# Kernel optimization log

Hardware: AMD Instinct MI355X
Metric: run time of the kernel (lower is better)

The kernel has to match this reference:

```python
"""One inference step of a 1-layer hybrid decoder trunk: parallel head groups (stick-breaking attention + gated linear attention) with adaLN conditioning, a squared-ReLU MLP and a final RMSNorm.

Inputs:
  x_prompt (BATCH, SEQ, D_MODEL), x_sample (DEC_BATCH, DEC_SEQ, D_MODEL)
  c_prompt (BATCH, D_MODEL), c_sample (DEC_BATCH, D_MODEL)  per-sequence conditioning
  cache_k, cache_v (DEPTH, N_PHYS, PAGE_SIZE, SB_HEADS, SB_HEAD_DIM)  paged stick-breaking K/V pool
  state_gla (DEPTH, DEC_BATCH, GLA_HEADS, GLA_KEY_DIM, GLA_VAL_DIM)  GLA recurrent state
  page_table (DEC_BATCH, N_PAGES) int32, N_PAGES = PAST_LEN // PAGE_SIZE
  weights (leading DEPTH axis per layer)
Returns the tuple:
  y_prompt (BATCH, SEQ, D_MODEL)
  y_sample (DEC_BATCH, DEC_SEQ, D_MODEL)
  k_prompt, v_prompt (DEPTH, BATCH, SEQ, SB_HEADS, SB_HEAD_DIM)   new K/V rows, positions 0..SEQ-1
  state_gla_prompt (DEPTH, BATCH, GLA_HEADS, GLA_KEY_DIM, GLA_VAL_DIM)   GLA state after SEQ tokens
  k_sample, v_sample (DEPTH, DEC_BATCH, DEC_SEQ, SB_HEADS, SB_HEAD_DIM)   new K/V rows, positions PAST_LEN..
  state_gla_sample (DEPTH, DEC_BATCH, GLA_HEADS, GLA_KEY_DIM, GLA_VAL_DIM)   GLA state after the new tokens
"""
import jax, jax.numpy as jnp
from jax import lax

D_MODEL = 1024
BATCH = 2
SEQ = 8192
DEPTH = 1
DEC_BATCH = 32
DEC_SEQ = 8
PAST_LEN = 8192
PAGE_SIZE = 128

SB_HEADS = 8
SB_HEAD_DIM = 64
SB_WIDTH = SB_HEADS * SB_HEAD_DIM
SB_BLOCK = 128
SB_BIAS_INIT = -6.0
GLA_HEADS = 4
GLA_KEY_DIM = 64
GLA_VAL_DIM = 128
GLA_QK_WIDTH = GLA_HEADS * GLA_KEY_DIM
GLA_V_WIDTH = GLA_HEADS * GLA_VAL_DIM
GLA_GATE_RANK = 16
GLA_GATE_TEMP = 16.0
GLA_CHUNK = 16
MIX_WIDTH = SB_WIDTH + GLA_V_WIDTH
D_FF = 4 * D_MODEL
NORM_EPS = 1e-6
IN_SPLITS = (SB_WIDTH, SB_WIDTH, SB_WIDTH, GLA_QK_WIDTH, GLA_QK_WIDTH, GLA_V_WIDTH, GLA_V_WIDTH, GLA_GATE_RANK)
IN_WIDTH = 3 * SB_WIDTH + 2 * GLA_QK_WIDTH + 2 * GLA_V_WIDTH + GLA_GATE_RANK


def rms_norm(x, gain):
    xf = x.astype(jnp.float32)
    y = xf * lax.rsqrt(jnp.mean(xf * xf, axis=-1, keepdims=True) + NORM_EPS)
    return (y * gain.astype(jnp.float32)).astype(x.dtype)


def split_columns(p):
    parts, start = [], 0
    for w in IN_SPLITS:
        parts.append(p[..., start:start + w])
        start += w
    return parts


def sb_block(q, k, v, q_pos, k_pos, bias):
    z = (jnp.einsum("bqhd,bkhd->bhqk", q, k).astype(jnp.float32) * (SB_HEAD_DIM ** -0.5)
         + bias.astype(jnp.float32)[None, :, None, None])
    causal = (k_pos[None, :] < q_pos[:, None])[None, None]
    log_stay = jnp.where(causal, jax.nn.log_sigmoid(-z), 0.0)
    log_after = lax.cumsum(log_stay, axis=3, reverse=True) - log_stay
    w = jnp.where(causal, jnp.exp(jax.nn.log_sigmoid(z) + log_after), 0.0)
    return jnp.einsum("bhqk,bkhd->bqhd", w.astype(v.dtype), v)


def stick_breaking_attention(q, k, v, q_offset, bias):
    B, Tq, H, Dh = q.shape
    Tk = k.shape[1]
    blk = SB_BLOCK if Tq % SB_BLOCK == 0 else Tq
    n = Tq // blk
    k_pos = jnp.arange(Tk, dtype=jnp.int32)
    q_pos = (q_offset + jnp.arange(Tq, dtype=jnp.int32)).reshape(n, blk)
    qb = q.reshape(B, n, blk, H, Dh).transpose(1, 0, 2, 3, 4)
    ob = lax.map(lambda a: sb_block(a[0], k, v, a[1], k_pos, bias), (qb, q_pos))
    return ob.transpose(1, 0, 2, 3, 4).reshape(B, Tq, H, Dh)


def gla_chunked(q, k, v, log_a, s0):
    B, T, H, DK = q.shape
    DV = v.shape[-1]
    C = GLA_CHUNK if T % GLA_CHUNK == 0 else T
    n = T // C

    def blocks(t):
        return t.astype(jnp.float32).reshape(B, n, C, H, t.shape[-1]).transpose(0, 3, 1, 2, 4)

    qc = blocks(q) * (DK ** -0.5)
    kc, vc, ac = blocks(k), blocks(v), blocks(log_a)
    b = jnp.cumsum(ac, axis=3)
    b_end = b[:, :, :, -1:, :]
    q_dec = qc * jnp.exp(b)
    k_inv = kc * jnp.exp(-b)
    tri = jnp.tril(jnp.ones((C, C), dtype=bool))
    scores = jnp.where(tri, jnp.einsum("bhncd,bhnsd->bhncs", q_dec, k_inv), 0.0)
    o_intra = jnp.einsum("bhncs,bhnsv->bhncv", scores, vc)
    ds = jnp.einsum("bhncd,bhncv->nbhdv", kc * jnp.exp(b_end - b), vc)
    decay = jnp.exp(b_end[:, :, :, 0, :]).transpose(2, 0, 1, 3)

    def step(s, inp):
        dec, d = inp
        return dec[..., None] * s + d, s

    s_final, s_start = lax.scan(step, s0.astype(jnp.float32), (decay, ds))
    o_inter = jnp.einsum("bhncd,nbhdv->bhncv", q_dec, s_start)
    o = (o_intra + o_inter).transpose(0, 2, 3, 1, 4).reshape(B, T, H, DV)
    return o.astype(v.dtype), s_final


def hybrid_layer(x, c, k_past, v_past, gla_s0, q_offset, w_ada, b_ada, g_mix, w_in, b_sb,
                 w_gla_gate, b_gla_gate, g_gla_out, w_out, g_ffn, w_up, w_down):
    B, T, _ = x.shape
    mod = jax.nn.silu(c) @ w_ada + b_ada
    sh1, sc1, ga1, sh2, sc2, ga2 = [m[:, None, :] for m in jnp.split(mod, 6, axis=-1)]
    h = rms_norm(x, g_mix) * (1.0 + sc1) + sh1
    q_sb, k_sb, v_sb, q_g, k_g, v_g, r_g, a_low = split_columns(h @ w_in)
    q_sb = q_sb.reshape(B, T, SB_HEADS, SB_HEAD_DIM)
    k_sb = k_sb.reshape(B, T, SB_HEADS, SB_HEAD_DIM)
    v_sb = v_sb.reshape(B, T, SB_HEADS, SB_HEAD_DIM)
    k_all = k_sb if k_past is None else jnp.concatenate([k_past, k_sb], axis=1)
    v_all = v_sb if v_past is None else jnp.concatenate([v_past, v_sb], axis=1)
    o_sb = stick_breaking_attention(q_sb, k_all, v_all, q_offset, b_sb).reshape(B, T, SB_WIDTH)
    log_a = jax.nn.log_sigmoid((a_low @ w_gla_gate + b_gla_gate).astype(jnp.float32)) / GLA_GATE_TEMP
    o_g, s_new = gla_chunked(q_g.reshape(B, T, GLA_HEADS, GLA_KEY_DIM),
                             k_g.reshape(B, T, GLA_HEADS, GLA_KEY_DIM),
                             v_g.reshape(B, T, GLA_HEADS, GLA_VAL_DIM),
                             log_a.reshape(B, T, GLA_HEADS, GLA_KEY_DIM), gla_s0)
    o_g = rms_norm(o_g, g_gla_out).reshape(B, T, GLA_V_WIDTH) * jax.nn.silu(r_g)
    x = x + ga1 * (jnp.concatenate([o_sb, o_g], axis=-1) @ w_out)
    h2 = rms_norm(x, g_ffn) * (1.0 + sc2) + sh2
    x = x + ga2 * (jnp.square(jax.nn.relu(h2 @ w_up)) @ w_down)
    return x, k_sb, v_sb, s_new


def setup_inputs(seed: int = 0) -> dict:
    key = jax.random.key(seed)
    ks = jax.random.split(key, 24)
    n_pages = PAST_LEN // PAGE_SIZE
    n_used = DEC_BATCH * n_pages
    n_phys = n_used + max(1, n_used // 4)
    f32 = jnp.float32
    nrm = lambda k, s, sc: jax.random.normal(k, s, f32) * sc
    perm = jax.random.permutation(ks[7], n_phys)[:n_used].astype(jnp.int32)
    return {
        "x_prompt": nrm(ks[0], (BATCH, SEQ, D_MODEL), 1.0),
        "x_sample": nrm(ks[1], (DEC_BATCH, DEC_SEQ, D_MODEL), 1.0),
        "c_prompt": nrm(ks[2], (BATCH, D_MODEL), 1.0),
        "c_sample": nrm(ks[3], (DEC_BATCH, D_MODEL), 1.0),
        "cache_k": nrm(ks[4], (DEPTH, n_phys, PAGE_SIZE, SB_HEADS, SB_HEAD_DIM), 1.0),
        "cache_v": nrm(ks[5], (DEPTH, n_phys, PAGE_SIZE, SB_HEADS, SB_HEAD_DIM), 1.0),
        "state_gla": nrm(ks[6], (DEPTH, DEC_BATCH, GLA_HEADS, GLA_KEY_DIM, GLA_VAL_DIM), 0.3),
        "page_table": perm.reshape(DEC_BATCH, n_pages),
        "w_ada": nrm(ks[8], (DEPTH, D_MODEL, 6 * D_MODEL), 0.5 * D_MODEL ** -0.5),
        "b_ada": nrm(ks[9], (DEPTH, 6 * D_MODEL), 0.01),
        "g_mix": 1.0 + nrm(ks[10], (DEPTH, D_MODEL), 0.02),
        "w_in": nrm(ks[11], (DEPTH, D_MODEL, IN_WIDTH), D_MODEL ** -0.5),
        "b_sb": SB_BIAS_INIT + nrm(ks[20], (DEPTH, SB_HEADS), 0.5),
        "w_gla_gate": nrm(ks[12], (DEPTH, GLA_GATE_RANK, GLA_QK_WIDTH), GLA_GATE_RANK ** -0.5),
        "b_gla_gate": nrm(ks[13], (DEPTH, GLA_QK_WIDTH), 0.01),
        "g_gla_out": 1.0 + nrm(ks[14], (DEPTH, GLA_VAL_DIM), 0.02),
        "w_out": nrm(ks[15], (DEPTH, MIX_WIDTH, D_MODEL), MIX_WIDTH ** -0.5),
        "g_ffn": 1.0 + nrm(ks[16], (DEPTH, D_MODEL), 0.02),
        "w_up": nrm(ks[17], (DEPTH, D_MODEL, D_FF), D_MODEL ** -0.5),
        "w_down": nrm(ks[18], (DEPTH, D_FF, D_MODEL), D_FF ** -0.5),
        "g_final": 1.0 + nrm(ks[19], (D_MODEL,), 0.02),
    }


def reference(x_prompt, x_sample, c_prompt, c_sample, cache_k, cache_v, state_gla, page_table,
              w_ada, b_ada, g_mix, w_in, b_sb, w_gla_gate, b_gla_gate, g_gla_out, w_out,
              g_ffn, w_up, w_down, g_final):
    n_dec = x_sample.shape[0]
    past_len = page_table.shape[1] * cache_k.shape[2]
    xp, xs = x_prompt, x_sample
    kp_l, vp_l, sp_l, ks_l, vs_l, ss_l = [], [], [], [], [], []
    for l in range(DEPTH):
        wl = (w_ada[l], b_ada[l], g_mix[l], w_in[l], b_sb[l], w_gla_gate[l], b_gla_gate[l],
              g_gla_out[l], w_out[l], g_ffn[l], w_up[l], w_down[l])
        s0 = jnp.zeros((xp.shape[0], GLA_HEADS, GLA_KEY_DIM, GLA_VAL_DIM), jnp.float32)
        xp, kp, vp, sp = hybrid_layer(xp, c_prompt, None, None, s0, 0, *wl)
        k_past = cache_k[l][page_table].reshape(n_dec, past_len, SB_HEADS, SB_HEAD_DIM)
        v_past = cache_v[l][page_table].reshape(n_dec, past_len, SB_HEADS, SB_HEAD_DIM)
        xs, kn, vn, sn = hybrid_layer(xs, c_sample, k_past, v_past, state_gla[l], past_len, *wl)
        kp_l.append(kp); vp_l.append(vp); sp_l.append(sp)
        ks_l.append(kn); vs_l.append(vn); ss_l.append(sn)
    y_prompt = rms_norm(xp, g_final)
    y_sample = rms_norm(xs, g_final)
    return (y_prompt, y_sample, jnp.stack(kp_l), jnp.stack(vp_l), jnp.stack(sp_l),
            jnp.stack(ks_l), jnp.stack(vs_l), jnp.stack(ss_l))
```

## Files before the change

### kernel.hip

```cpp
#include <hip/hip_runtime.h>
#include <hip/hip_bf16.h>
#include <cstdio>
#include <cstdint>
namespace pg8 {
#define PG8_LAS __attribute__((address_space(3)))
typedef unsigned short bf16_t;
typedef short bf16x8 __attribute__((ext_vector_type(8)));
typedef float f32x4 __attribute__((ext_vector_type(4)));
typedef unsigned u32x4 __attribute__((ext_vector_type(4)));
constexpr int BM = 256, BK = 64, HALF = 128, HTB = HALF * BK * 2  , STAGE_BYTES = 8 * HTB, NXCD = 8, WGM = 8;

__host__ __device__ __forceinline__ int lds_byte(int r, int c) { const int st = (r >> 4) * 2 + (c >> 5), rr = r & 15, cc = c & 31, ob = rr * 64 + cc * 2; return st * 1024 + (ob ^ (((ob >> 9) & 1) << 5)); }
__host__ __device__ __forceinline__ void stage_rc(int b, int& R, int& C) { const int st = b / 1024, sb = b % 1024, swz = sb ^ (((sb >> 9) & 1) << 5); R = (st >> 1) * 16 + swz / 64; C = (st & 1) * 32 + (swz % 64) / 2; }
__host__ __device__ __forceinline__ int perm32(int rho) { const int n = rho >> 4, i = rho & 15; return 8 * (i >> 2) + 4 * n + (i & 3); }

struct Unit { int pm, pn; };
struct Gemm { const bf16_t* A; const bf16_t* Bt; int M, N, K; };

struct StaticOrder {
    int nM, nN, nwg, G, c;
    __host__ __device__ void init(int M, int N, int G_, int c_) { nM = M / BM; nN = N / BM; nwg = nM * nN; G = G_; c = c_; }
    __host__ __device__ bool next(int i, Unit& u) const {
        const long L = (long)i * G + c; if (L >= nwg) return false;
        int wgid = (int)L; { const int q = nwg / NXCD, r = nwg % NXCD, xcd = wgid % NXCD, off = wgid / NXCD; wgid = (xcd < r ? xcd * (q + 1) : r * (q + 1) + (xcd - r) * q) + off; }
// ... 293 lines not shown
  #pragma unroll
  for(int r=0;r<16;++r){
    float e0=__builtin_amdgcn_exp2f(c0[r]), e1=__builtin_amdgcn_exp2f(c1[r]);
    if(MASK){ const int kv=64*jb+crow(r,hi); if(kv>=qrel)e0=0.f; if(kv+32>=qrel)e1=0.f; }
    c0[r]=1.f+e0; c1[r]=1.f+e1; }
  float P2[8],P3[8],T[8];
  #pragma unroll
  for(int c=0;c<4;++c){ P2[c]=c0[4*c]*c0[4*c+1]; P3[c]=P2[c]*c0[4*c+2]; T[c]=__builtin_amdgcn_rcpf(P3[c]*c0[4*c+3]);
                        P2[4+c]=c1[4*c]*c1[4*c+1]; P3[4+c]=P2[4+c]*c1[4*c+2]; T[4+c]=__builtin_amdgcn_rcpf(P3[4+c]*c1[4*c+3]); }
  float Tl[8],Th[8];
  #pragma unroll
  for(int c=0;c<8;++c){ auto rr=__builtin_amdgcn_permlane32_swap(__float_as_uint(T[c]),__float_as_uint(T[c]),false,false); Tl[c]=__uint_as_float(rr[0]); Th[c]=__uint_as_float(rr[1]); }
  float E=carry;
  float off[8];
  #pragma unroll
  for(int c=7;c>=0;--c){ off[c]=hi?E:E*Th[c]; E=E*(Tl[c]*Th[c]); }
  carry=E;
  #pragma unroll
  for(int c=0;c<4;++c){
    { const float g=T[c]*off[c], R1=c0[4*c]*g, R2=P2[c]*g, R3=P3[c]*g; c0[4*c]=R1-g; c0[4*c+1]=R2-R1; c0[4*c+2]=R3-R2; c0[4*c+3]=off[c]-R3; }
    { const float g=T[4+c]*off[4+c], R1=c1[4*c]*g, R2=P2[4+c]*g, R3=P3[4+c]*g; c1[4*c]=R1-g; c1[4*c+1]=R2-R1; c1[4*c+2]=R3-R2; c1[4*c+3]=off[4+c]-R3; } }
}
__device__ __forceinline__ void pv(f32x16*o,lds_cptr vp,const f32x16&w0,const f32x16&w1){
  u32x4 pw[4];
  #pragma unroll
  for(int k=0;k<2;++k)
    #pragma unroll
    for(int j=0;j<4;++j){ pw[k][j]=cvtpk_s(w0[8*k+2*j],w0[8*k+2*j+1]); pw[2+k][j]=cvtpk_s(w1[8*k+2*j],w1[8*k+2*j+1]); }
  #pragma unroll
  for(int d0=0;d0<2;++d0)
    #pragma unroll
    for(int ks=0;ks<4;++ks){ const s16x4 lo=vtr(vp+d0*4096+ks*1024), hh=vtr(vp+d0*4096+ks*1024+512);
      const bf16x8 vf={lo[0],lo[1],lo[2],lo[3],hh[0],hh[1],hh[2],hh[3]};
      o[d0]=SBA_MFMA(__builtin_bit_cast(bf16x8,pw[ks]),vf,o[d0]); }
}
__device__ __forceinline__ void attn_unit(int b,int h,int qb,const bf16*Q,const bf16*__restrict__ K,const bf16*__restrict__ V,bf16*O,char*shm,float bias2){
  int tid_=threadIdx.x; asm volatile("":"+v"(tid_)); const int tid=tid_,lane=tid&63,r32=lane&31,hi=lane>>5; const int wid=__builtin_amdgcn_readfirstlane(tid>>6);
  const long rowbase=(long)b*SEQ; const int q0=qb*QB;
  const bf16*Qw=Q+(rowbase+q0+wid*QBLK)*DM+h*D;
  const bf16*Kh=K+rowbase*DM+h*D,*Vh=V+rowbase*DM+h*D;
  const unsigned lds0=(unsigned)(uintptr_t)shm;
  const bf16*ksrc=Kh+(long)lane*DM+wid*8;
  const bf16*vsrc=Vh+(long)(16*(wid&3)+(lane>>2))*DM+(wid>>2)*32+(lane&3)*8;
  const unsigned kdst=lds0+LDS_K+wid*1024, vdst=lds0+LDS_V+wid*1024;
  const int NT=(q0+QB)/KVBLK;
  #define DMA_KV(s_,slot_) do{ const long t_=(long)(NT-1-(s_))*KVBLK*DM; glds16(ksrc+t_,(unsigned)__builtin_amdgcn_readfirstlane(kdst+(slot_)*SLOTB)); glds16(vsrc+t_,(unsigned)__builtin_amdgcn_readfirstlane(vdst+(slot_)*SLOTB)); }while(0)
  bf16x8 qr[4];
  #pragma unroll
  for(int d0=0;d0<4;++d0)qr[d0]=*reinterpret_cast<const bf16x8*>(&Qw[(long)r32*DM+d0*16+hi*8]);
  DMA_KV(0,0); DMA_KV(1,1);
  const lds_cptr shm3=(lds_cptr)shm; const lds_cptr kp0=shm3+LDS_K+hi*1024+r32*16; const lds_cptr vp0=shm3+LDS_V+((lane>>4)&1)*32+(lane&3)*8+(4*hi+((lane&15)>>2))*64;
  f32x16 o[2];o[0]=f32x16{};o[1]=f32x16{}; f32x16 bv;
  #pragma unroll
  for(int r=0;r<16;++r)bv[r]=bias2;
  asm volatile("":"+v"(bv));
  float carry=1.f; const int qrel=wid*QBLK+r32;
  int slot=0;
  for(int s=0;s<NT;++s){
    if(s+1<NT) asm volatile("s_waitcnt vmcnt(2) lgkmcnt(0)\n\ts_barrier":::"memory"); else asm volatile("s_waitcnt vmcnt(0) lgkmcnt(0)\n\ts_barrier":::"memory");
    if(s+2<NT){ const int ns=(slot==0)?2:slot-1; DMA_KV(s+2,ns); }
    const lds_cptr kp=kp0+slot*SLOTB;
    f32x16 c0=bv,c1=bv;
    #pragma unroll
    for(int d0=0;d0<4;++d0){
      const bf16x8 k0=*(const __attribute__((address_space(3))) bf16x8*)(kp+d0*2048), k1=*(const __attribute__((address_space(3))) bf16x8*)(kp+d0*2048+512);
      c0=SBA_MFMA(k0,qr[d0],c0); c1=SBA_MFMA(k1,qr[d0],c1); }
    if(s<4) sb_weights<true>(c0,c1,carry,hi,3-s,qrel); else sb_weights<false>(c0,c1,carry,hi,0,0);
    pv(o,vp0+slot*SLOTB,c0,c1);
    slot=(slot==2)?0:slot+1;
  }
  #undef DMA_KV
  bf16*Ow=O+(rowbase+q0+wid*QBLK)*OP+h*D;
  { bf16*stg=(bf16*)(shm+LDS_OST)+wid*2048;
    #pragma unroll
    for(int r=0;r<16;++r){const int orow=crow(r,hi);
      #pragma unroll
      for(int d0=0;d0<2;++d0)stg[orow*64+d0*32+r32]=__float2bfloat16(o[d0][r]);}
    asm volatile("s_waitcnt lgkmcnt(0)":::"memory");
    #pragma unroll
    for(int i=0;i<4;++i){const int row=i*8+(lane>>3),ch=lane&7; const u32x4 v=*(const u32x4*)(stg+row*64+ch*8); *(u32x4*)(Ow+(long)row*OP+ch*8)=v;} }
  asm volatile("s_waitcnt vmcnt(0) lgkmcnt(0)\n\ts_barrier":::"memory");
}
}
namespace sbd {
using sba::bf16x8; using sba::f32x16; using sba::u32x4; using sba::bf16; using sba::crow; using sba::cvtpk_s;
typedef float f32x4 __attribute__((ext_vector_type(4)));
#define RLXA __ATOMIC_RELAXED, __HIP_MEMORY_SCOPE_AGENT
template<bool NEWK> __device__ __forceinline__ void weights32(f32x16&c,float&carry,int hi,int q){
  #pragma unroll
  for(int r=0;r<16;++r){ float e=__builtin_amdgcn_exp2f(c[r]);
    if(NEWK){ const int kv=crow(r,hi); if(kv>=8||kv>=q)e=0.f; }
    c[r]=1.f+e; }
  float P2[4],P3[4],T[4],Tl[4],Th[4],off[4];
  #pragma unroll
  for(int k=0;k<4;++k){ P2[k]=c[4*k]*c[4*k+1]; P3[k]=P2[k]*c[4*k+2]; T[k]=__builtin_amdgcn_rcpf(P3[k]*c[4*k+3]); }
  #pragma unroll
  for(int k=0;k<4;++k){ auto s=__builtin_amdgcn_permlane32_swap(__float_as_uint(T[k]),__float_as_uint(T[k]),false,false); Tl[k]=__uint_as_float(s[0]); Th[k]=__uint_as_float(s[1]); }
  float E=carry;
  #pragma unroll
  for(int k=3;k>=0;--k){ off[k]=hi?E:E*Th[k]; E=E*(Tl[k]*Th[k]); }
  carry=E;
  #pragma unroll
  for(int k=0;k<4;++k){ const float g=T[k]*off[k], R1=c[4*k]*g, R2=P2[k]*g, R3=P3[k]*g; c[4*k]=R1-g; c[4*k+1]=R2-R1; c[4*k+2]=R3-R2; c[4*k+3]=off[k]-R3; }
}
struct Raw { f32x4 k[8]; float v[32]; };
__device__ __forceinline__ void load_tile(Raw&R,const float*kb,const float*vb){
  #pragma unroll
  for(int d0=0;d0<4;++d0){ R.k[2*d0]=__builtin_nontemporal_load((const f32x4*)(kb+16*d0)); R.k[2*d0+1]=__builtin_nontemporal_load((const f32x4*)(kb+16*d0+4)); }
  #pragma unroll
  for(int d0=0;d0<2;++d0)
    #pragma unroll
    for(int ks=0;ks<2;++ks)
      #pragma unroll
      for(int j=0;j<8;++j) R.v[(d0*2+ks)*8+j]=__builtin_nontemporal_load(vb+(size_t)(16*ks+8*(j>>2)+(j&3))*512+32*d0);
}
struct Frag { bf16x8 k[4]; bf16x8 v[4]; };
__device__ __forceinline__ void cvt_tile(Frag&F,const Raw&R){
  #pragma unroll
  for(int d0=0;d0<4;++d0){ u32x4 p; p[0]=cvtpk_s(R.k[2*d0][0],R.k[2*d0][1]); p[1]=cvtpk_s(R.k[2*d0][2],R.k[2*d0][3]); p[2]=cvtpk_s(R.k[2*d0+1][0],R.k[2*d0+1][1]); p[3]=cvtpk_s(R.k[2*d0+1][2],R.k[2*d0+1][3]); F.k[d0]=__builtin_bit_cast(bf16x8,p); }
  #pragma unroll
  for(int i=0;i<4;++i){ u32x4 p;
    #pragma unroll
    for(int j=0;j<4;++j) p[j]=cvtpk_s(R.v[8*i+2*j],R.v[8*i+2*j+1]);
    F.v[i]=__builtin_bit_cast(bf16x8,p); }
}
template<bool NEWK> __device__ __forceinline__ void tile_step(const Frag&F,const bf16x8*qr,const f32x16&bv,f32x16*o,float&carry,int hi,int q){
  f32x16 c=bv;
  #pragma unroll
  for(int d0=0;d0<4;++d0) c=SBA_MFMA(F.k[d0],qr[d0],c);
  weights32<NEWK>(c,carry,hi,q);
  u32x4 pw[2];
  #pragma unroll
  for(int k=0;k<2;++k)
    #pragma unroll
    for(int j=0;j<4;++j) pw[k][j]=cvtpk_s(c[8*k+2*j],c[8*k+2*j+1]);
  #pragma unroll
  for(int d0=0;d0<2;++d0)
    #pragma unroll
    for(int ks=0;ks<2;++ks) o[d0]=SBA_MFMA(__builtin_bit_cast(bf16x8,pw[ks]),F.v[d0*2+ks],o[d0]);
}
__device__ __forceinline__ void decode_unit(int smp,int j,const float*cache_k,const float*cache_v,const int*page_table,const bf16*Q,const bf16*Kn,const bf16*Vn,const float*b_sb,
                                            float*part,float*rtot,unsigned*cnt,bf16*MIX,volatile __attribute__((address_space(3))) unsigned*flag){
  int tid_=threadIdx.x; asm volatile("":"+v"(tid_)); const int tid=tid_,lane=tid&63,r32=lane&31,hi=lane>>5; const int h=__builtin_amdgcn_readfirstlane(tid>>6);
  const float bias2=b_sb[h]*1.4426950408889634f;
  f32x16 bv;
  #pragma unroll
  for(int r=0;r<16;++r)bv[r]=bias2;
  const long srow=16384+8*smp;
  bf16x8 qr[4];
  #pragma unroll
  for(int d0=0;d0<4;++d0){ bf16x8 z={0,0,0,0,0,0,0,0}; if(r32<8) z=*reinterpret_cast<const bf16x8*>(Q+(srow+r32)*512+h*64+d0*16+hi*8); qr[d0]=z; }
  f32x16 o[2]; o[0]=f32x16{}; o[1]=f32x16{}; float carry=1.f;
  if(j==7){
    Frag F;
    #pragma unroll
    for(int d0=0;d0<4;++d0){ bf16x8 z={0,0,0,0,0,0,0,0}; if(r32<8) z=*reinterpret_cast<const bf16x8*>(Kn+(srow+r32)*512+h*64+d0*16+hi*8); F.k[d0]=z; }
    #pragma unroll
    for(int d0=0;d0<2;++d0){
      bf16x8 z={0,0,0,0,0,0,0,0};
      #pragma unroll
      for(int jj=0;jj<4;++jj) z[jj]=*reinterpret_cast<const short*>(Vn+(srow+4*hi+jj)*512+h*64+32*d0+r32);
      F.v[d0*2]=z; F.v[d0*2+1]=(bf16x8){0,0,0,0,0,0,0,0}; }
    tile_step<true>(F,qr,bv,o,carry,hi,r32);
  }
  const int*pt=page_table+smp*64+8*j;
  Raw R; Frag F;
  #define ROWK(tt) (cache_k+(((size_t)pt[(tt)>>2]*128+(size_t)(((tt)&3)*32+r32))*8+h)*64+8*hi)
  #define ROWV(tt) (cache_v+(((size_t)pt[(tt)>>2]*128+(size_t)(((tt)&3)*32+4*hi))*8+h)*64+r32)
  load_tile(R,ROWK(31),ROWV(31)); cvt_tile(F,R);
  for(int tt=31;tt>=0;--tt){
    if(tt>0) load_tile(R,ROWK(tt-1),ROWV(tt-1));
    tile_step<false>(F,qr,bv,o,carry,hi,r32);
    if(tt>0) cvt_tile(F,R);
  }
  #undef ROWK
  #undef ROWV
  const int unit=smp*8+j;
  int l2_=threadIdx.x; asm volatile("":"+v"(l2_)); const int lane2=l2_&63, r32b=lane2&31, hib=lane2>>5;
  unsigned*pp=(unsigned*)part+((size_t)unit*8+h)*512;
  #pragma unroll
  for(int r=0;r<4;++r)
    #pragma unroll
    for(int d0=0;d0<2;++d0) __hip_atomic_store(pp+(r+4*hib)*64+32*d0+r32b,__float_as_uint(o[d0][r]),RLXA);
  if(lane2<8) __hip_atomic_store((unsigned*)rtot+((size_t)unit*8+h)*8+lane2,__float_as_uint(carry),RLXA);
  asm volatile("s_waitcnt vmcnt(0)":::"memory");
  __syncthreads();
  if(tid==0){ const unsigned old=__hip_atomic_fetch_add(cnt+64*smp,1u,RLXA); flag[0]=(old==7u)?1u:0u; }
  __syncthreads();
  const bool last=flag[0]!=0u;
  __syncthreads();
  if(last){
    const int q=lane2>>3,dc=(lane2&7)*8; float acc[8];
    #pragma unroll
    for(int i=0;i<8;++i)acc[i]=0.f;
    float f=1.f;
    for(int jj=7;jj>=0;--jj){ const size_t u=(size_t)smp*8+jj; const unsigned*src=(const unsigned*)part+(u*8+h)*512+q*64+dc;
      #pragma unroll
      for(int i=0;i<8;++i) acc[i]+=f*__uint_as_float(__hip_atomic_load(src+i,RLXA));
      f*=__uint_as_float(__hip_atomic_load((const unsigned*)rtot+(u*8+h)*8+q,RLXA)); }
    u32x4 w; w[0]=cvtpk_s(acc[0],acc[1]); w[1]=cvtpk_s(acc[2],acc[3]); w[2]=cvtpk_s(acc[4],acc[5]); w[3]=cvtpk_s(acc[6],acc[7]);
    *(u32x4*)(MIX+(srow+q)*1024+h*64+dc)=w;
  }
}
}
namespace gla {
using sba::bf16; using sba::cvtpk_s;
typedef short bf16x8 __attribute__((ext_vector_type(8)));
typedef short bf16x4 __attribute__((ext_vector_type(4)));
typedef float f32x4 __attribute__((ext_vector_type(4)));
typedef unsigned u32x4 __attribute__((ext_vector_type(4)));
typedef unsigned u32x2 __attribute__((ext_vector_type(2)));
#define GLAS __attribute__((address_space(3)))
constexpr int GP=1792;
constexpr int L_QD=0,L_KI=9216,L_KET=18432,L_VT=27648,L_DEC=46080,L_EXR=46336,L_TOT=46592,L_SSQ=48640,L_END=50688;
#define GMFMA(a,b,c) __builtin_amdgcn_mfma_f32_16x16x32_bf16((a),(b),(c),0,0,0)
__device__ __forceinline__ float bf2f(short s){ return __uint_as_float(((unsigned)(unsigned short)s)<<16); }
__device__ __forceinline__ short f2bf(float f){ return (short)(cvtpk_s(f,0.f)&0xffffu); }
template<int MODE,bool FULL> __device__ __forceinline__ void chunk(const bf16*G,bf16*MIX,long m0,int ntok,int h,GLAS char*L,f32x4(&S)[4],const float(&wg)[16],float bg,float gain,float&dseg){
  int tid_=threadIdx.x; asm volatile("":"+v"(tid_)); const int tid=tid_,lane=tid&63,c=lane,fr=lane&15,fq=lane>>4; const int w=__builtin_amdgcn_readfirstlane(tid>>6); const int g=w;
  const short*Gs=(const short*)G;
  float bl[8]; float run=0.f;
  bf16x8 al0[8],al1[8]; short kraw[8],qraw[8],vraw[16];
  #pragma unroll
  for(int i=0;i<8;++i){ const int t=8*g+i; const bool ok=FULL||t<ntok; const long row=ok?(m0+t):m0; const bf16x8*ap=(const bf16x8*)(Gs+row*GP+1536); al0[i]=ap[0]; al1[i]=ap[1];
    kraw[i]=Gs[row*GP+256+64*h+c]; qraw[i]=(MODE==1)?Gs[row*GP+64*h+c]:(short)0; }
  #pragma unroll
  for(int i=0;i<16;++i){ const int t=16*(tid>>7)+i; const bool ok=FULL||t<ntok; const long row=ok?(m0+t):m0; vraw[i]=Gs[row*GP+512+128*h+(tid&127)]; }
  #pragma unroll
  for(int i=0;i<8;++i){ const int t=8*g+i; float la=0.f;
    if(FULL||t<ntok){ const bf16x8 a0=al0[i],a1=al1[i]; float x=bg;
      #pragma unroll
      for(int j=0;j<8;++j){ x+=bf2f(a0[j])*wg[j]; x+=bf2f(a1[j])*wg[8+j]; }
      la=(fminf(x,0.f)-__logf(1.f+__expf(-fabsf(x))))*0.0625f; }
    run+=la; bl[i]=run; }
  GLAS float*TOT=(GLAS float*)(L+L_TOT);
  TOT[g*64+c]=run;
  __syncthreads();
  float prefix=0.f,total=0.f;
  #pragma unroll
  for(int gg=0;gg<8;++gg){ const float v=TOT[gg*64+c]; total+=v; if(gg<g)prefix+=v; }
  const float bref=0.5f*total;
  float ke[8];
  #pragma unroll
  for(int i=0;i<8;++i){ const int t=8*g+i; const float b=prefix+bl[i]; float kk=0.f,qq=0.f;
    if(FULL||t<ntok){ kk=bf2f(kraw[i]); if(MODE==1) qq=bf2f(qraw[i]); }
    ke[i]=kk*__expf(total-b);
    if(MODE==1){ *(GLAS short*)(L+L_QD+t*144+c*2)=f2bf(qq*0.125f*__expf(b-bref)); *(GLAS short*)(L+L_KI+t*144+c*2)=f2bf(kk*__expf(bref-b)); } }
  { u32x4 p; p[0]=cvtpk_s(ke[0],ke[1]); p[1]=cvtpk_s(ke[2],ke[3]); p[2]=cvtpk_s(ke[4],ke[5]); p[3]=cvtpk_s(ke[6],ke[7]); *(GLAS u32x4*)(L+L_KET+c*144+g*16)=p; }
  if(g==0){ const float d=__expf(total); ((GLAS float*)(L+L_DEC))[c]=d; ((GLAS float*)(L+L_EXR))[c]=__expf(bref); dseg*=d; }
  { const int dv=tid&127,tg=tid>>7; float vv[16];
    #pragma unroll
    for(int i=0;i<16;++i){ const int t=16*tg+i; vv[i]=(FULL||t<ntok)?bf2f(vraw[i]):0.f; }
    u32x4 p0,p1;
    #pragma unroll
    for(int j=0;j<4;++j){ p0[j]=cvtpk_s(vv[2*j],vv[2*j+1]); p1[j]=cvtpk_s(vv[8+2*j],vv[8+2*j+1]); }
    *(GLAS u32x4*)(L+L_VT+dv*144+tg*32)=p0; *(GLAS u32x4*)(L+L_VT+dv*144+tg*32+16)=p1; }
  __syncthreads();
  const int dvl=16*w+fr;
  f32x4 O[4];
  if(MODE==1){
    f32x4 PT[4][4];
    #pragma unroll
    for(int st=0;st<4;++st)
      #pragma unroll
      for(int tt=0;tt<4;++tt){ f32x4 acc={0.f,0.f,0.f,0.f};
        if(st<=tt){
          #pragma unroll
          for(int kk=0;kk<2;++kk){ const bf16x8 a=*(GLAS const bf16x8*)(L+L_KI+(16*st+fr)*144+(32*kk+8*fq)*2), b=*(GLAS const bf16x8*)(L+L_QD+(16*tt+fr)*144+(32*kk+8*fq)*2); acc=GMFMA(a,b,acc); }
          if(st==tt){
            #pragma unroll
            for(int i=0;i<4;++i) if(4*fq+i>fr) acc[i]=0.f; } }
        PT[st][tt]=acc; }
    #pragma unroll
    for(int tt=0;tt<4;++tt){ O[tt]=(f32x4){0.f,0.f,0.f,0.f};
// ... 154 lines not shown
#pragma unroll
    for (int j = 0; j < 4; ++j) { v[j] = xr[64 * j]; s += (v[j].x * v[j].x + v[j].y * v[j].y) + (v[j].z * v[j].z + v[j].w * v[j].w); }
    const float rstd = rsqrtf(wave_sum(s) * (1.f / D) + NORM_EPS);
#pragma unroll
    for (int j = 0; j < 4; ++j) { const f32x4 g = ((const f32x4*)gain)[lane + 64 * j]; xr[64 * j] = v[j] * rstd * g; }
}
__device__ __forceinline__ int bidx_of_row(int m) { return m < MP ? (m >> 13) : 2 + ((m - MP) >> 3); }

struct Args { const float* in[21]; const int* page_table; float* out; unsigned char* ws; };
static_assert(sizeof(Args) == 24 * 8, "Args has no padding");

__global__ void __launch_bounds__(NWAVES * 64, 2) mk_fwd(Args args) {
    extern __shared__ __attribute__((aligned(16))) unsigned char lds[];
    LAS unsigned char* L = (LAS unsigned char*)lds;
    volatile LAS unsigned* MISC = (volatile LAS unsigned*)(L + MISC_OFF);
    const int tid = threadIdx.x, lane = tid & 63, wave = __builtin_amdgcn_readfirstlane(tid >> 6);
    const int G = gridDim.x; const int bx = blockIdx.x; const int vcu = (G % 8 == 0) ? (bx % 8) * (G / 8) + bx / 8 : bx;
    unsigned char* ws = args.ws;
    unsigned* ctl = (unsigned*)(ws + WS_CTL);
    const float *x_prompt = args.in[0], *x_sample = args.in[1], *c_prompt = args.in[2], *c_sample = args.in[3], *cache_k = args.in[4], *cache_v = args.in[5], *state_gla = args.in[6];
    const float *w_ada = args.in[8], *b_ada = args.in[9], *g_mix = args.in[10], *w_in = args.in[11], *b_sb = args.in[12], *w_gate = args.in[13], *b_gate = args.in[14], *g_gla_out = args.in[15];
    const float *w_out = args.in[16], *g_ffn = args.in[17], *w_up = args.in[18], *w_down = args.in[19], *g_final = args.in[20];
    float* out = args.out;
    float* MOD = (float*)(ws + WS_MOD);
    bf16 *Win_t = (bf16*)(ws + WS_WIN), *Wo_t = (bf16*)(ws + WS_WO), *Wup_t = (bf16*)(ws + WS_WUP), *Wdn_t = (bf16*)(ws + WS_WDN);
    bf16 *XN = (bf16*)(ws + WS_XN), *QB = (bf16*)(ws + WS_Q), *KB = (bf16*)(ws + WS_K), *VB = (bf16*)(ws + WS_V), *GB = (bf16*)(ws + WS_G), *MIX = (bf16*)(ws + WS_MIX), *HB = (bf16*)(ws + WS_H);
    float* X1 = (float*)(ws + WS_X1);
    float *SLOC = (float*)(ws + WS_SLOC), *DSEG = (float*)(ws + WS_DSEG), *DPART = (float*)(ws + WS_DPART), *DRTOT = (float*)(ws + WS_DRTOT);
    for (int u = tid; u < (LDS_BYTES - MISC_OFF) / 4; u += NWAVES * 64) ((LAS unsigned*)(L + MISC_OFF))[u] = 0u;
    __syncthreads();
    XcdBarrier bar = xcd_barrier_post(ctl + CW_BAR, MISC + 8);
    const int gw = vcu * NWAVES + wave, NGW = G * NWAVES;

    if (vcu < 96) {
        LAS float* s = (LAS float*)L;
        for (int i = tid; i < NMODR * D; i += NWAVES * 64) { const int r = i >> 10, k = i & 1023; const float c = r < 2 ? c_prompt[r * D + k] : c_sample[(r - 2) * D + k]; s[k * NMODR + r] = c / (1.f + __expf(-c)); }
        __syncthreads();
        const int col = 64 * vcu + lane, k0 = 128 * wave;
        float acc[NMODR];
#pragma unroll
        for (int r = 0; r < NMODR; ++r) acc[r] = 0.f;
#pragma unroll 4
        for (int kk = 0; kk < 128; ++kk) { const int k = k0 + kk; const float w = w_ada[(size_t)k * MODW + col];
#pragma unroll
            for (int r = 0; r < NMODR; ++r) acc[r] += s[k * NMODR + r] * w; }
        __syncthreads();
        LAS float* red = (LAS float*)L;
#pragma unroll
        for (int r = 0; r < NMODR; ++r) red[(wave * NMODR + r) * 64 + lane] = acc[r];
        __syncthreads();
        for (int o = tid; o < NMODR * 64; o += NWAVES * 64) { const int r = o >> 6, l = o & 63; float t = b_ada[64 * vcu + l];
#pragma unroll
            for (int w8 = 0; w8 < 8; ++w8) t += red[(w8 * NMODR + r) * 64 + l];
            MOD[r * MODW + 64 * vcu + l] = t; }
        __syncthreads();
    }
    {
        LAS float* scr = (LAS float*)(L + wave * 16384);
        constexpr int I_IN = (D / 64) * (NIN / 32), I_O = (D / 64) * (D / 32), I_UP = (D / 64) * (FF / 32), I_DN = (FF / 64) * (D / 32);
        constexpr int NITEMS = I_IN + I_O + I_UP + I_DN;
        for (int it = gw; it < NITEMS; it += NGW) {
            int r = it;
            if (r < I_IN) { p0_transpose_item(w_in, D, NIN_REAL, NIN, Win_t, scr, r, lane); continue; } r -= I_IN;
            if (r < I_O) { p0_transpose_item(w_out, D, D, D, Wo_t, scr, r, lane); continue; } r -= I_O;
            if (r < I_UP) { p0_transpose_item(w_up, D, FF, FF, Wup_t, scr, r, lane); continue; } r -= I_UP;
            p0_transpose_item(w_down, FF, D, D, Wdn_t, scr, r, lane);
        }
    }
    xcd_barrier(bar);
    for (int m = gw; m < M; m += NGW) { const float* xr = m < MP ? x_prompt + (size_t)m * D : x_sample + (size_t)(m - MP) * D; const float* md = MOD + (size_t)bidx_of_row(m) * MODW;
        norm_mod_row_bf16(lane, xr, g_mix, md + 1024, md, XN + (size_t)m * D); }
    xcd_barrier(bar);
    {
        pg8::Gemm g{XN, Win_t, M, NIN, D}; pg8::StaticOrder S; S.init(M, NIN, G, bx);
        pg8::EpiInProj E{QB, KB, VB, GB, out + OK_P, out + OV_P, out + OK_S - (size_t)MP * 512, out + OV_S - (size_t)MP * 512, QSCALE};
        pg8::gemm_phase<pg8::EpiInProj, pg8::StaticOrder, true, true>(L, g, S, E);
    }
    xcd_barrier(bar);
#if defined(PROBE_GLA2) || defined(PROBE_GLA1)
    for (int rep_ = 0; rep_ < 2; ++rep_)
#endif
    for (int u = vcu; u < 256; u += G) gla::pass1_unit(u, (const gla::bf16*)GB, w_gate, b_gate, g_gla_out, SLOC, DSEG, (LAS char*)L);
    xcd_barrier(bar);
#ifdef PROBE_SB2
    for (int rep_ = 0; rep_ < 2; ++rep_)
#endif
    for (int v = vcu; v < 256; v += G) {
        const int bh = v >> 4, s = v & 15, b = bh >> 3, h = bh & 7; const float bias2 = b_sb[h] * 1.4426950408889634f;
        sba::attn_unit(b, h, 31 - s, (const sba::bf16*)QB, (const sba::bf16*)KB, (const sba::bf16*)VB, (sba::bf16*)MIX, (char*)lds, bias2);
        sba::attn_unit(b, h, s, (const sba::bf16*)QB, (const sba::bf16*)KB, (const sba::bf16*)VB, (sba::bf16*)MIX, (char*)lds, bias2);
    }
#ifdef PROBE_GLA2
    for (int rep_ = 0; rep_ < 2; ++rep_)
#endif
    for (int u = vcu; u < 256; u += G) gla::pass3_unit(u, (const gla::bf16*)GB, (gla::bf16*)MIX, w_gate, b_gate, g_gla_out, SLOC, DSEG, out + OSG_P, (LAS char*)L);
#ifdef PROBE_DEC2
    for (int rep_ = 0; rep_ < 2; ++rep_)
#endif
    for (int u = vcu; u < 256; u += G) sbd::decode_unit(u >> 3, u & 7, cache_k, cache_v, args.page_table, (const sba::bf16*)QB, (const sba::bf16*)KB, (const sba::bf16*)VB, b_sb, DPART, DRTOT, ctl + CW_DEC, (sba::bf16*)MIX, MISC + 16);
#ifdef PROBE_GLAS2
    for (int rep_ = 0; rep_ < 2; ++rep_)
#endif
    for (int u = vcu; u < 128; u += G) gla::sample_unit(u, (const gla::bf16*)GB, (gla::bf16*)MIX, w_gate, b_gate, g_gla_out, state_gla, out + OSG_S, (LAS char*)L);
    xcd_barrier(bar);
    {
        pg8::Gemm g{MIX, Wo_t, MP, D, D}; pg8::StaticOrder S; S.init(MP, D, G, bx);
        pg8::EpiResGate E{x_prompt, x_sample - (size_t)MP * D, X1, MOD + 2048};
        pg8::gemm_phase<pg8::EpiResGate, pg8::StaticOrder, true, true>(L, g, S, E);
        thin::EpiResGateS Es{x_sample, X1 + (size_t)MP * D, MOD + 2048, D};
        for (int t0 = vcu; t0 < 256; t0 += G) thin::run<8>(MIX + (size_t)MP * D, D, Wo_t, D, D, 32, t0, 256, (LAS float*)L, Es);
    }
    xcd_barrier(bar);
    for (int m = gw; m < M; m += NGW) { const float* md = MOD + (size_t)bidx_of_row(m) * MODW; norm_mod_row_bf16(lane, X1 + (size_t)m * D, g_ffn, md + 4096, md + 3072, XN + (size_t)m * D); }
    xcd_barrier(bar);
    {
        pg8::Gemm g{XN, Wup_t, MP, FF, D}; pg8::StaticOrder S; S.init(MP, FF, G, bx);
        pg8::EpiRelu2 E{HB, FF};
        pg8::gemm_phase<pg8::EpiRelu2, pg8::StaticOrder, true, true>(L, g, S, E);
        thin::EpiRelu2S Es{HB + (size_t)MP * FF, FF};
        for (int t0 = 4 * vcu; t0 < 1024; t0 += 4 * G) thin::run<2>(XN + (size_t)MP * D, D, Wup_t, D, D, 128, t0, 1024, (LAS float*)L, Es);
    }
    xcd_barrier(bar);
    {
        pg8::Gemm g{HB, Wdn_t, MP, D, FF}; pg8::StaticOrder S; S.init(MP, D, G, bx);
        pg8::EpiResGate E{X1, X1, out + OY, MOD + 5120};
        pg8::gemm_phase<pg8::EpiResGate, pg8::StaticOrder, true, true>(L, g, S, E);
        thin::EpiResGateS Es{X1 + (size_t)MP * D, out + OY + (size_t)MP * D, MOD + 5120, D};
        for (int t0 = vcu; t0 < 256; t0 += G) thin::run<8>(HB + (size_t)MP * FF, FF, Wdn_t, FF, FF, 32, t0, 256, (LAS float*)L, Es);
    }
    xcd_barrier(bar);
    for (int m = gw; m < M; m += NGW) norm_row_f32_inplace(lane, out + OY + (size_t)m * D, g_final);
}

extern "C" void kernel_launch(void* const* d_in, const int* in_sizes, int n_in, void* d_out, int out_size, void* d_ws, size_t ws_size, hipStream_t stream) {
    static int grid = 0;
    if (grid == 0) {
        if (n_in != 21 || (size_t)out_size != OUT_TOTAL || ws_size < WS_END) { fprintf(stderr, "kernel_launch: unexpected sizes: n_in %d out %d ws %zu\n", n_in, out_size, ws_size); grid = -1; return; }
        int dev = 0, cus = 0, per_cu = 0;
        if (hipGetDevice(&dev) != hipSuccess || hipDeviceGetAttribute(&cus, hipDeviceAttributeMultiprocessorCount, dev) != hipSuccess) { grid = -1; return; }
        if (hipFuncSetAttribute((const void*)mk_fwd, hipFuncAttributeMaxDynamicSharedMemorySize, LDS_BYTES) != hipSuccess) { fprintf(stderr, "kernel_launch: hipFuncSetAttribute failed\n"); grid = -1; return; }
        if (hipOccupancyMaxActiveBlocksPerMultiprocessor(&per_cu, (const void*)mk_fwd, NWAVES * 64, LDS_BYTES) != hipSuccess || per_cu < 1) { fprintf(stderr, "kernel_launch: occupancy query says %d\n", per_cu); }
        (void)hipGetLastError();
        grid = cus;
    }
    if (grid < 0) return;
    if (hipMemsetAsync((char*)d_ws + WS_CTL, 0, CTL_ZERO_BYTES, stream) != hipSuccess) return;
    Args a{};
    for (int i = 0; i < 21; ++i) a.in[i] = (const float*)d_in[i];
    a.page_table = (const int*)d_in[7]; a.out = (float*)d_out; a.ws = (unsigned char*)d_ws;
    hipLaunchKernelGGL(mk_fwd, dim3(grid), dim3(NWAVES * 64), LDS_BYTES, stream, a);
    const hipError_t le = hipPeekAtLastError();
    if (le != hipSuccess) fprintf(stderr, "kernel_launch: launch failed: %s\n", hipGetErrorName(le));
}
```

Measured before the change: 1.277 ms.

## Add 8-wave SB attention and interleave it with per-wave paged decode

Adds a new sb8 stick-breaking attention unit with a triple-buffered K/V DMA pipeline, where the QK product of the next tile is issued before the weights and PV of the current tile. The per-sequence decode is changed so each wave handles one head and signals completion through a per-(sample, head) counter taken with a wave-level atomic, which removes the block-wide syncthreads and LDS flag. The phase schedule alternates by CU parity between prefill attention and decode, so half the CUs start on memory-bound decode while the others run compute-bound attention, aiming to overlap the two. Risks: the counter indexing changed from 64*smp to 64*(smp*8+h), which needs a larger or re-zeroed control area. The variable `wave` used in the call is not shown being defined, and the parity split may leave work unbalanced across CUs.

```diff
diff --git a/kernel.hip b/kernel.hip
--- a/kernel.hip
+++ b/kernel.hip
@@ -399,6 +399,103 @@
   asm volatile("s_waitcnt vmcnt(0) lgkmcnt(0)\n\ts_barrier":::"memory");
 }
 }
+namespace sb8 {
+typedef sba::bf16 bf16; using sba::bf16x8; using sba::s16x4; using sba::f32x16; using sba::u32x4; using sba::lds_cptr; using sba::glds16; using sba::vtr;
+constexpr int SEQ=sba::SEQ,D=sba::D,DM=sba::DM,OP=sba::OP,QBLK=sba::QBLK,QB=sba::QB,KVBLK=sba::KVBLK,NSLOT=sba::NSLOT,SLOTB=sba::SLOTB;
+constexpr int LDS_K=sba::LDS_K,LDS_V=sba::LDS_V,LDS_OST=sba::LDS_OST;
+__device__ __forceinline__ unsigned cvtpk_a(float lo,float hi){ unsigned r; asm("v_cvt_pk_bf16_f32 %0, %1, %2":"=v"(r):"v"(lo),"v"(hi)); return r; }
+template<bool MASK> __device__ __forceinline__ void weights(f32x16&c0,f32x16&c1,float&carry,int hi,int thr){
+  #pragma unroll
+  for(int r=0;r<16;++r){ float e0=__builtin_amdgcn_exp2f(c0[r]), e1=__builtin_amdgcn_exp2f(c1[r]);
+    if(MASK){ if(r>=thr)e0=0.f; if(32+r>=thr)e1=0.f; }
+    c0[r]=e0; c1[r]=e1; }
+  float q0=1.f+c0[0], q1=1.f+c1[0];
+  #pragma unroll
+  for(int r=1;r<16;++r){ const float e0=c0[r], e1=c1[r]; c0[r]=q0*e0; c1[r]=q1*e1; q0=__builtin_fmaf(q0,e0,q0); q1=__builtin_fmaf(q1,e1,q1); }
+  const float t0=__builtin_amdgcn_rcpf(q0), t1=__builtin_amdgcn_rcpf(q1);
+  auto s1=__builtin_amdgcn_permlane32_swap(__float_as_uint(t1),__float_as_uint(t1),false,false);
+  auto s0=__builtin_amdgcn_permlane32_swap(__float_as_uint(t0),__float_as_uint(t0),false,false);
+  const float t1l=__uint_as_float(s1[0]),t1h=__uint_as_float(s1[1]),t0l=__uint_as_float(s0[0]),t0h=__uint_as_float(s0[1]);
+  const float off1=hi?carry:carry*t1h; const float E=carry*(t1l*t1h);
+  const float off0=hi?E:E*t0h; carry=E*(t0l*t0h);
+  const float g1=t1*off1, g0=t0*off0;
+  #pragma unroll
+  for(int r=0;r<16;++r){ c0[r]*=g0; c1[r]*=g1; }
+}
+__device__ __forceinline__ void pv(f32x16*o,lds_cptr vp,const f32x16&w0,const f32x16&w1){
+  u32x4 pw[4];
+  #pragma unroll
+  for(int k=0;k<2;++k)
+    #pragma unroll
+    for(int j=0;j<4;++j){ pw[k][j]=cvtpk_a(w0[8*k+2*j],w0[8*k+2*j+1]); pw[2+k][j]=cvtpk_a(w1[8*k+2*j],w1[8*k+2*j+1]); }
+  #pragma unroll
+  for(int d0=0;d0<2;++d0)
+    #pragma unroll
+    for(int ks=0;ks<4;++ks){ const s16x4 lo=vtr(vp+d0*4096+(ks>>1)*2048+(ks&1)*512), hh=vtr(vp+d0*4096+(ks>>1)*2048+(ks&1)*512+256);
+      const bf16x8 vf={lo[0],lo[1],lo[2],lo[3],hh[0],hh[1],hh[2],hh[3]};
+      o[d0]=SBA_MFMA(__builtin_bit_cast(bf16x8,pw[ks]),vf,o[d0]); }
+}
+__device__ __forceinline__ void qk(f32x16&c0,f32x16&c1,lds_cptr kp,const bf16x8*qr,const f32x16&bv){
+  bf16x8 kf[8];
+  #pragma unroll
+  for(int d0=0;d0<4;++d0){ kf[2*d0]=*(const __attribute__((address_space(3))) bf16x8*)(kp+d0*2048); kf[2*d0+1]=*(const __attribute__((address_space(3))) bf16x8*)(kp+d0*2048+512); }
+  c0=SBA_MFMA(kf[0],qr[0],bv); c1=SBA_MFMA(kf[1],qr[0],bv);
+  #pragma unroll
+  for(int d0=1;d0<4;++d0){ c0=SBA_MFMA(kf[2*d0],qr[d0],c0); c1=SBA_MFMA(kf[2*d0+1],qr[d0],c1); }
+}
+__device__ __forceinline__ void attn_unit(int b,int h,int qb,const bf16*Q,const bf16*__restrict__ K,const bf16*__restrict__ V,bf16*O,char*shm,float bias2){
+  int tid_=threadIdx.x; asm volatile("":"+v"(tid_)); const int tid=tid_,lane=tid&63,r32=lane&31,hi=lane>>5; const int wid=__builtin_amdgcn_readfirstlane(tid>>6);
+  const long rowbase=(long)b*SEQ; const int q0=qb*QB;
+  const bf16*Qw=Q+(rowbase+q0+wid*QBLK)*DM+h*D;
+  const bf16*Kh=K+rowbase*DM+h*D,*Vh=V+rowbase*DM+h*D;
+  const unsigned lds0=(unsigned)(uintptr_t)shm;
+  const bf16*ksrc=Kh+(long)lane*DM+wid*8;
+  const bf16*vsrc=Vh+(long)(16*(wid&3)+(lane>>2))*DM+(wid>>2)*32+(lane&3)*8;
+  const unsigned kdst=lds0+LDS_K+wid*1024, vdst=lds0+LDS_V+wid*1024;
+  const int NT=(q0+QB)/KVBLK;
+  #define DMA8_K(s_,slot_) do{ const long t_=(long)(NT-1-(s_))*KVBLK*DM; glds16(ksrc+t_,(unsigned)__builtin_amdgcn_readfirstlane(kdst+(slot_)*SLOTB)); }while(0)
+  #define DMA8_V(s_,slot_) do{ const long t_=(long)(NT-1-(s_))*KVBLK*DM; glds16(vsrc+t_,(unsigned)__builtin_amdgcn_readfirstlane(vdst+(slot_)*SLOTB)); }while(0)
+  bf16x8 qr[4];
+  #pragma unroll
+  for(int d0=0;d0<4;++d0)qr[d0]=*reinterpret_cast<const bf16x8*>(&Qw[(long)r32*DM+d0*16+hi*8]);
+  DMA8_K(0,0);
+  DMA8_K(1,1); DMA8_V(0,0);
+  DMA8_K(2,2); DMA8_V(1,1);
+  const int kperm=16*((r32>>2)&1)+(r32&3)+4*(r32>>3);
+  const lds_cptr shm3=(lds_cptr)shm; const lds_cptr kp0=shm3+LDS_K+hi*1024+kperm*16; const lds_cptr vp0=shm3+LDS_V+((lane>>4)&1)*32+(lane&3)*8+(16*hi+((lane&15)>>2))*64;
+  f32x16 o[2];o[0]=f32x16{};o[1]=f32x16{}; f32x16 bv;
+  #pragma unroll
+  for(int r=0;r<16;++r)bv[r]=bias2;
+  asm volatile("":"+v"(bv));
+  float carry=1.f; const int qrel=wid*QBLK+r32;
+  f32x16 a0,a1,b0,b1;
+  asm volatile("s_waitcnt vmcnt(4) lgkmcnt(0)\n\ts_barrier":::"memory");
+  qk(a0,a1,kp0,qr,bv);
+  int ks1=1,vs0=0;
+  #define STEP8(C0,C1,N0,N1,st_) do{ const int st=(st_); \
+    if(st+2<NT) asm volatile("s_waitcnt vmcnt(2) lgkmcnt(0)\n\ts_barrier":::"memory"); else if(st+2==NT) asm volatile("s_waitcnt vmcnt(1) lgkmcnt(0)\n\ts_barrier":::"memory"); else asm volatile("s_waitcnt vmcnt(0) lgkmcnt(0)\n\ts_barrier":::"memory"); \
+    { const int kfree=(ks1==0)?2:ks1-1; const int vfree=(vs0==0)?2:vs0-1; if(st+3<NT) DMA8_K(st+3,kfree); if(st+2<NT) DMA8_V(st+2,vfree); } \
+    if(st+1<NT) qk(N0,N1,kp0+ks1*SLOTB,qr,bv); \
+    __builtin_amdgcn_sched_barrier(0); \
+    if(st<4) weights<true>(C0,C1,carry,hi,qrel-64*(3-st)-16*hi); else weights<false>(C0,C1,carry,hi,0); \
+    pv(o,vp0+vs0*SLOTB,C0,C1); \
+    ks1=(ks1==2)?0:ks1+1; vs0=(vs0==2)?0:vs0+1; }while(0)
+  for(int it=0;it<NT;it+=2){ STEP8(a0,a1,b0,b1,it); STEP8(b0,b1,a0,a1,it+1); }
+  #undef STEP8
+  #undef DMA8_K
+  #undef DMA8_V
+  bf16*Ow=O+(rowbase+q0+wid*QBLK)*OP+h*D;
+  { bf16*stg=(bf16*)(shm+LDS_OST)+wid*2048;
+    #pragma unroll
+    for(int r=0;r<16;++r){const int orow=sba::crow(r,hi);
+      #pragma unroll
+      for(int d0=0;d0<2;++d0)stg[orow*64+d0*32+r32]=__float2bfloat16(o[d0][r]);}
+    asm volatile("s_waitcnt lgkmcnt(0)":::"memory");
+    #pragma unroll
+    for(int i=0;i<4;++i){const int row=i*8+(lane>>3),ch=lane&7; const u32x4 v=*(const u32x4*)(stg+row*64+ch*8); *(u32x4*)(Ow+(long)row*OP+ch*8)=v;} }
+  asm volatile("s_waitcnt vmcnt(0) lgkmcnt(0)\n\ts_barrier":::"memory");
+}
+}
 namespace sbd {
 using sba::bf16x8; using sba::f32x16; using sba::u32x4; using sba::bf16; using sba::crow; using sba::cvtpk_s;
 typedef float f32x4 __attribute__((ext_vector_type(4)));
@@ -456,9 +553,9 @@
     #pragma unroll
     for(int ks=0;ks<2;++ks) o[d0]=SBA_MFMA(__builtin_bit_cast(bf16x8,pw[ks]),F.v[d0*2+ks],o[d0]);
 }
-__device__ __forceinline__ void decode_unit(int smp,int j,const float*cache_k,const float*cache_v,const int*page_table,const bf16*Q,const bf16*Kn,const bf16*Vn,const float*b_sb,
-                                            float*part,float*rtot,unsigned*cnt,bf16*MIX,volatile __attribute__((address_space(3))) unsigned*flag){
-  int tid_=threadIdx.x; asm volatile("":"+v"(tid_)); const int tid=tid_,lane=tid&63,r32=lane&31,hi=lane>>5; const int h=__builtin_amdgcn_readfirstlane(tid>>6);
+__device__ __forceinline__ void decode_wave(int smp,int j,int h,const float*cache_k,const float*cache_v,const int*page_table,const bf16*Q,const bf16*Kn,const bf16*Vn,const float*b_sb,
+                                            float*part,float*rtot,unsigned*cnt,bf16*MIX){
+  int tid_=threadIdx.x; asm volatile("":"+v"(tid_)); const int lane=tid_&63,r32=lane&31,hi=lane>>5;
   const float bias2=b_sb[h]*1.4426950408889634f;
   f32x16 bv;
   #pragma unroll
@@ -501,12 +598,10 @@
     for(int d0=0;d0<2;++d0) __hip_atomic_store(pp+(r+4*hib)*64+32*d0+r32b,__float_as_uint(o[d0][r]),RLXA);
   if(lane2<8) __hip_atomic_store((unsigned*)rtot+((size_t)unit*8+h)*8+lane2,__float_as_uint(carry),RLXA);
   asm volatile("s_waitcnt vmcnt(0)":::"memory");
-  __syncthreads();
-  if(tid==0){ const unsigned old=__hip_atomic_fetch_add(cnt+64*smp,1u,RLXA); flag[0]=(old==7u)?1u:0u; }
-  __syncthreads();
-  const bool last=flag[0]!=0u;
-  __syncthreads();
-  if(last){
+  unsigned old=0u;
+  if(lane2==0) old=__hip_atomic_fetch_add(cnt+64*(smp*8+h),1u,RLXA);
+  old=(unsigned)__builtin_amdgcn_readfirstlane((int)old);
+  if(old==7u){
     const int q=lane2>>3,dc=(lane2&7)*8; float acc[8];
     #pragma unroll
     for(int i=0;i<8;++i)acc[i]=0.f;
@@ -827,25 +922,30 @@
 #endif
     for (int u = vcu; u < 256; u += G) gla::pass1_unit(u, (const gla::bf16*)GB, w_gate, b_gate, g_gla_out, SLOC, DSEG, (LAS char*)L);
     xcd_barrier(bar);
+    for (int rep = 0; rep < 2; ++rep) {
+        const bool do_sb = ((vcu & 1) == rep);
+        if (do_sb) {
 #ifdef PROBE_SB2
-    for (int rep_ = 0; rep_ < 2; ++rep_)
+            for (int rep_ = 0; rep_ < 2; ++rep_)
 #endif
-    for (int v = vcu; v < 256; v += G) {
-        const int bh = v >> 4, s = v & 15, b = bh >> 3, h = bh & 7; const float bias2 = b_sb[h] * 1.4426950408889634f;
-        sba::attn_unit(b, h, 31 - s, (const sba::bf16*)QB, (const sba::bf16*)KB, (const sba::bf16*)VB, (sba::bf16*)MIX, (char*)lds, bias2);
-        sba::attn_unit(b, h, s, (const sba::bf16*)QB, (const sba::bf16*)KB, (const sba::bf16*)VB, (sba::bf16*)MIX, (char*)lds, bias2);
-    }
-#ifdef PROBE_GLA2
+            for (int v = vcu; v < 256; v += G) {
+                const int bh = v >> 4, s = v & 15, b = bh >> 3, h = bh & 7; const float bias2 = b_sb[h] * 1.4426950408889634f;
+                sb8::attn_unit(b, h, 31 - s, (const sba::bf16*)QB, (const sba::bf16*)KB, (const sba::bf16*)VB, (sba::bf16*)MIX, (char*)lds, bias2);
+                sb8::attn_unit(b, h, s, (const sba::bf16*)QB, (const sba::bf16*)KB, (const sba::bf16*)VB, (sba::bf16*)MIX, (char*)lds, bias2);
+            }
+        } else {
+#ifdef PROBE_DEC2
+            for (int rep_ = 0; rep_ < 2; ++rep_)
+#endif
+            for (int u = vcu; u < 256; u += G)
+                sbd::decode_wave(u >> 3, u & 7, wave, cache_k, cache_v, args.page_table, (const sba::bf16*)QB, (const sba::bf16*)KB, (const sba::bf16*)VB, b_sb, DPART, DRTOT, ctl + CW_DEC, (sba::bf16*)MIX);
+            asm volatile("s_waitcnt vmcnt(0)" ::: "memory"); __syncthreads();
+        }
+    }
+#if defined(PROBE_GLA2)
     for (int rep_ = 0; rep_ < 2; ++rep_)
 #endif
     for (int u = vcu; u < 256; u += G) gla::pass3_unit(u, (const gla::bf16*)GB, (gla::bf16*)MIX, w_gate, b_gate, g_gla_out, SLOC, DSEG, out + OSG_P, (LAS char*)L);
-#ifdef PROBE_DEC2
-    for (int rep_ = 0; rep_ < 2; ++rep_)
-#endif
-    for (int u = vcu; u < 256; u += G) sbd::decode_unit(u >> 3, u & 7, cache_k, cache_v, args.page_table, (const sba::bf16*)QB, (const sba::bf16*)KB, (const sba::bf16*)VB, b_sb, DPART, DRTOT, ctl + CW_DEC, (sba::bf16*)MIX, MISC + 16);
-#ifdef PROBE_GLAS2
-    for (int rep_ = 0; rep_ < 2; ++rep_)
-#endif
     for (int u = vcu; u < 128; u += G) gla::sample_unit(u, (const gla::bf16*)GB, (gla::bf16*)MIX, w_gate, b_gate, g_gla_out, state_gla, out + OSG_S, (LAS char*)L);
     xcd_barrier(bar);
     {
```

Result: faster. 1.169 ms (-8.5%).
